# Kernel optimization log

Measured on AMD Instinct MI355X. Metric: run time of the kernel, lower is better.

Reference implementation:

```python
"""Interleaved hybrid backbone for a diffusion / flow-matching generator over latent tokens.

Layer i uses token mixer (i mod 2): 0 = bidirectional Conformer convolution module,
1 = bidirectional multi-scale retention (RetNet, chunkwise-recurrent form). Every layer is
followed by a dense SwiGLU FFN. All sub-layers are pre-RMSNorm with adaLN modulation
(shift, scale, gate from SiLU(c) for latent tokens, SiLU(c_ctx) for context tokens) and plain
residual adds; one final RMSNorm on the latent stream.

The context sequence is an un-noised prefix of the same trunk (same weights). Context tokens
read only context tokens; latent tokens read all context tokens and all latent tokens:
  * convolution module: context and latent are two separate sequences (zero padding each);
  * retention: one context scan per direction, and each latent scan starts from its own
    direction's final context state.

Inputs:  x (BATCH, SEQ, D_MODEL), c (BATCH, D_MODEL), ctx (BATCH, CTX_LEN, D_MODEL),
         c_ctx (D_MODEL,), plus per-layer parameters stacked along a leading layer axis.
Output:  latent stream (BATCH, SEQ, D_MODEL).
"""
import jax, jax.numpy as jnp
from jax import lax

D_MODEL = 1024
BATCH = 1
SEQ = 16384
DEPTH = 4

CTX_LEN = 256
GRID_W = 64
N_MIXERS = 2
CONV_KERNEL = 31
CONV_PAD = CONV_KERNEL // 2
RET_HEADS = 4
RET_DK = D_MODEL // RET_HEADS
RET_DV = 2 * RET_DK
RET_QK_W = RET_HEADS * RET_DK
RET_V_W = RET_HEADS * RET_DV
RET_IN_W = 2 * RET_QK_W + 3 * RET_V_W
RET_CHUNK = 128
ROPE_BASE = 10000.0
D_FF = -(-8 * D_MODEL // (3 * 256)) * 256
NORM_EPS = 1e-6
LN_EPS = 1e-5


def rms_norm(x, g):
    xf = x.astype(jnp.float32)
    y = xf * lax.rsqrt(jnp.mean(jnp.square(xf), axis=-1, keepdims=True) + NORM_EPS)
    return y.astype(x.dtype) * g


def layer_norm(x, g, b):
    xf = x.astype(jnp.float32)
    mu = jnp.mean(xf, axis=-1, keepdims=True)
    var = jnp.mean(jnp.square(xf - mu), axis=-1, keepdims=True)
    return ((xf - mu) * lax.rsqrt(var + LN_EPS)).astype(x.dtype) * g + b


def swiglu(h, w_in, w_out):
    gt, up = jnp.split(h @ w_in, 2, axis=-1)
    return (jax.nn.silu(gt) * up) @ w_out


def conv_module(h, pw1_w, pw1_b, dw_w, dw_b, ln_g, ln_b, pw2_w, pw2_b):
    """Conformer convolution module on one sequence h (B, T, D)."""
    a, gt = jnp.split(h @ pw1_w + pw1_b, 2, axis=-1)
    u = a * jax.nn.sigmoid(gt)
    u = lax.conv_general_dilated(
        u, dw_w[:, None, :].astype(u.dtype), window_strides=(1,),
        padding=[(CONV_PAD, CONV_PAD)], dimension_numbers=("NWC", "WIO", "NWC"),
        feature_group_count=D_MODEL) + dw_b
    u = jax.nn.silu(layer_norm(u, ln_g, ln_b))
    return u @ pw2_w + pw2_b


def axial_rope(n_rows):
    """2D axial rotary tables (T, RET_DK): first half of dims rotates by row, second by column."""
    row = jnp.repeat(jnp.arange(n_rows, dtype=jnp.float32), GRID_W)
    col = jnp.tile(jnp.arange(GRID_W, dtype=jnp.float32), n_rows)
    quarter = RET_DK // 4
    inv = ROPE_BASE ** (-jnp.arange(quarter, dtype=jnp.float32) / quarter)
    ar = row[:, None] * inv
    ac = col[:, None] * inv
    ang = jnp.concatenate([ar, ar, ac, ac], axis=-1)
    return jnp.cos(ang), jnp.sin(ang)


def apply_rope(t, cos, sin):
    r1, r2, c1, c2 = jnp.split(t, 4, axis=-1)
    rot = jnp.concatenate([-r2, r1, -c2, c1], axis=-1)
    return t * cos[None, :, None, :].astype(t.dtype) + rot * sin[None, :, None, :].astype(t.dtype)


def retention_scan(q, k, v, gamma, state0):
    """Chunkwise-recurrent retention. q, k: (B, H, T, DK); v: (B, H, T, DV); gamma: (H,);
    state0: (B, H, DK, DV) float32. Returns outputs (B, H, T, DV) float32 and final state."""
    b, h, t, _ = q.shape
    n = t // RET_CHUNK

    def chunks(a):
        return jnp.moveaxis(a.astype(jnp.float32).reshape(b, h, n, RET_CHUNK, a.shape[-1]), 2, 0)

    log_g = jnp.log(gamma.astype(jnp.float32))
    idx = jnp.arange(RET_CHUNK, dtype=jnp.float32)
    rel = idx[:, None] - idx[None, :]
    decay_intra = jnp.where(rel >= 0, jnp.exp(jnp.maximum(rel, 0.0)[None] * log_g[:, None, None]), 0.0)
    q_decay = jnp.exp((idx + 1.0)[None, :] * log_g[:, None])
    k_decay = jnp.exp((RET_CHUNK - 1.0 - idx)[None, :] * log_g[:, None])
    chunk_decay = jnp.exp(RET_CHUNK * log_g)[:, None, None]

    def step(state, qkv):
        qc, kc, vc = qkv
        scores = jnp.einsum('bhid,bhjd->bhij', qc, kc) * decay_intra
        out = (jnp.einsum('bhij,bhjv->bhiv', scores, vc)
               + jnp.einsum('bhid,bhdv->bhiv', qc, state) * q_decay[None, :, :, None])
        state = state * chunk_decay + jnp.einsum('bhjd,bhjv->bhdv', kc * k_decay[None, :, :, None], vc)
        return state, out

    state, out = lax.scan(step, state0, (chunks(q), chunks(k), chunks(v)))
    out = jnp.moveaxis(out, 0, 2).reshape(b, h, t, -1)
    return out, state


def head_norm(y):
    y = y * lax.rsqrt(jnp.mean(jnp.square(y), axis=-1, keepdims=True) + NORM_EPS)
    b, h, t, dv = y.shape
    return y.transpose(0, 2, 1, 3).reshape(b, t, h * dv)


def retention_mixer(h_lat, h_ctx, w_in, log2_eps, w_out, cos, sin, need_ctx_out):
    """Bidirectional multi-scale retention with context prefix state carry-over."""
    gamma = 1.0 - jnp.exp2(log2_eps.astype(jnp.float32))

    def project(h, rope):
        b, t, _ = h.shape
        q, k, v, gf, gb = jnp.split(
            h @ w_in, [RET_QK_W, 2 * RET_QK_W, 2 * RET_QK_W + RET_V_W, 2 * RET_QK_W + 2 * RET_V_W], axis=-1)
        q = q.reshape(b, t, RET_HEADS, RET_DK)
        k = k.reshape(b, t, RET_HEADS, RET_DK)
        if rope:
            q = apply_rope(q, cos, sin)
            k = apply_rope(k, cos, sin)
        k = k * (RET_DK ** -0.5)
        v = v.reshape(b, t, RET_HEADS, RET_DV)
        heads = lambda a: a.transpose(0, 2, 1, 3)
        return heads(q), heads(k), heads(v), gf, gb

    flip = lambda a: jnp.flip(a, axis=2)
    q_c, k_c, v_c, gf_c, gb_c = project(h_ctx, False)
    q_l, k_l, v_l, gf_l, gb_l = project(h_lat, True)
    zero = jnp.zeros((h_lat.shape[0], RET_HEADS, RET_DK, RET_DV), jnp.float32)

    yf_c, s_f = retention_scan(q_c, k_c, v_c, gamma[0], zero)
    yb_c, s_b = retention_scan(flip(q_c), flip(k_c), flip(v_c), gamma[1], zero)
    yf_l, _ = retention_scan(q_l, k_l, v_l, gamma[0], s_f)
    yb_l, _ = retention_scan(flip(q_l), flip(k_l), flip(v_l), gamma[1], s_b)

    def merge(yf, yb, gf, gb):
        y = jax.nn.silu(gf) * head_norm(yf).astype(gf.dtype) + jax.nn.silu(gb) * head_norm(yb).astype(gb.dtype)
        return y @ w_out

    out_lat = merge(yf_l, flip(yb_l), gf_l, gb_l)
    out_ctx = merge(yf_c, flip(yb_c), gf_c, gb_c) if need_ctx_out else None
    return out_lat, out_ctx


def setup_inputs(seed: int = 0) -> dict:
    key = jax.random.key(seed)
    ks = jax.random.split(key, 24)
    n_conv = (DEPTH + N_MIXERS - 1) // N_MIXERS
    n_ret = DEPTH // N_MIXERS
    nrm = lambda k, shape, fan_in, s=1.0: jax.random.normal(k, shape, jnp.float32) * (s * fan_in ** -0.5)
    gain = lambda k, shape: 1.0 + 0.02 * jax.random.normal(k, shape, jnp.float32)
    bias = lambda k, shape: 0.02 * jax.random.normal(k, shape, jnp.float32)
    log2_eps = (-5.0 - jnp.arange(RET_HEADS, dtype=jnp.float32))[None, None, :] \
        + 0.1 * jax.random.normal(ks[17], (n_ret, 2, RET_HEADS), jnp.float32)
    return {
        "x": jax.random.normal(ks[0], (BATCH, SEQ, D_MODEL), jnp.float32),
        "c": jax.random.normal(ks[1], (BATCH, D_MODEL), jnp.float32),
        "ctx": jax.random.normal(ks[2], (BATCH, CTX_LEN, D_MODEL), jnp.float32),
        "c_ctx": jax.random.normal(ks[3], (D_MODEL,), jnp.float32),
        "mod_w": nrm(ks[4], (DEPTH, D_MODEL, 6 * D_MODEL), D_MODEL, 0.5),
        "mod_b": bias(ks[5], (DEPTH, 6 * D_MODEL)),
        "norm1_g": gain(ks[6], (DEPTH, D_MODEL)),
        "norm2_g": gain(ks[7], (DEPTH, D_MODEL)),
        "conv_pw1_w": nrm(ks[8], (n_conv, D_MODEL, 2 * D_MODEL), D_MODEL),
        "conv_pw1_b": bias(ks[9], (n_conv, 2 * D_MODEL)),
        "conv_dw_w": nrm(ks[10], (n_conv, CONV_KERNEL, D_MODEL), CONV_KERNEL),
        "conv_dw_b": bias(ks[11], (n_conv, D_MODEL)),
        "conv_ln_g": gain(ks[12], (n_conv, D_MODEL)),
        "conv_ln_b": bias(ks[13], (n_conv, D_MODEL)),
        "conv_pw2_w": nrm(ks[14], (n_conv, D_MODEL, D_MODEL), D_MODEL),
        "conv_pw2_b": bias(ks[15], (n_conv, D_MODEL)),
        "ret_w_in": nrm(ks[16], (n_ret, D_MODEL, RET_IN_W), D_MODEL),
        "ret_log2_eps": log2_eps,
        "ret_w_out": nrm(ks[18], (n_ret, RET_V_W, D_MODEL), RET_V_W),
        "ffn_w_in": nrm(ks[19], (DEPTH, D_MODEL, 2 * D_FF), D_MODEL),
        "ffn_w_out": nrm(ks[20], (DEPTH, D_FF, D_MODEL), D_FF),
        "final_norm_g": gain(ks[21], (D_MODEL,)),
    }


def reference(x, c, ctx, c_ctx, mod_w, mod_b, norm1_g, norm2_g,
              conv_pw1_w, conv_pw1_b, conv_dw_w, conv_dw_b, conv_ln_g, conv_ln_b, conv_pw2_w, conv_pw2_b,
              ret_w_in, ret_log2_eps, ret_w_out, ffn_w_in, ffn_w_out, final_norm_g):
    n_tok = x.shape[1]
    ROWS = n_tok // GRID_W
    cos, sin = axial_rope(ROWS)
    silu_c = jax.nn.silu(c)[:, None, :]
    silu_cc = jax.nn.silu(c_ctx)
    ctx_s = ctx

    for i in range(DEPTH):
        last = i == DEPTH - 1
        j = i // N_MIXERS
        m_lat = jnp.split(silu_c @ mod_w[i] + mod_b[i], 6, axis=-1)
        m_ctx = jnp.split(silu_cc @ mod_w[i] + mod_b[i], 6, axis=-1)
        h_lat = rms_norm(x, norm1_g[i]) * (1 + m_lat[1]) + m_lat[0]

        if i % N_MIXERS == 0:
            conv_args = (conv_pw1_w[j], conv_pw1_b[j], conv_dw_w[j], conv_dw_b[j],
                         conv_ln_g[j], conv_ln_b[j], conv_pw2_w[j], conv_pw2_b[j])
            y_lat = conv_module(h_lat, *conv_args)
            if not last:
                h_ctx = rms_norm(ctx_s, norm1_g[i]) * (1 + m_ctx[1]) + m_ctx[0]
                y_ctx = conv_module(h_ctx, *conv_args)
        else:
            h_ctx = rms_norm(ctx_s, norm1_g[i]) * (1 + m_ctx[1]) + m_ctx[0]
            y_lat, y_ctx = retention_mixer(h_lat, h_ctx, ret_w_in[j], ret_log2_eps[j], ret_w_out[j],
                                           cos, sin, not last)

        x = x + m_lat[2] * y_lat
        x = x + m_lat[5] * swiglu(rms_norm(x, norm2_g[i]) * (1 + m_lat[4]) + m_lat[3], ffn_w_in[i], ffn_w_out[i])
        if not last:
            ctx_s = ctx_s + m_ctx[2] * y_ctx
            ctx_s = ctx_s + m_ctx[5] * swiglu(rms_norm(ctx_s, norm2_g[i]) * (1 + m_ctx[4]) + m_ctx[3],
                                              ffn_w_in[i], ffn_w_out[i])

    return rms_norm(x, final_norm_g)
```

## Files before the change

### kernel.hip

```cpp
#include <hip/hip_runtime.h>
#include <cstdio>
#include <cstdint>
#include <utility>

#ifndef ONE_LAUNCH
#define ONE_LAUNCH 1
#endif

typedef unsigned short bf16_t;
typedef short bf16x8 __attribute__((ext_vector_type(8)));
typedef float f32x4 __attribute__((ext_vector_type(4)));
typedef float f32x2 __attribute__((ext_vector_type(2)));
typedef unsigned u32x2 __attribute__((ext_vector_type(2)));
typedef unsigned u32x4 __attribute__((ext_vector_type(4)));
typedef __bf16 bf16x2_t __attribute__((ext_vector_type(2)));
typedef short s16x4 __attribute__((ext_vector_type(4)));
#define LAS __attribute__((address_space(3)))

constexpr int D = 1024, T = 16384, TC = 256, R = T + TC, NH = 4, DK = 256, DV = 512, QKW = 1024, VW = 2048, INW = 8192, DFF = 2816, FF2 = 5632, CK = 31, DEPTH = 4;
constexpr int NSLOT = 33;
constexpr float NORM_EPS = 1e-6f, LN_EPS = 1e-5f;

constexpr size_t MiB = 1u << 20, KiB = 1u << 10;
constexpr size_t WS_CTL = 0, CTL_ZERO_BYTES = 1 * MiB;
// ... 32 lines not shown
    v += __builtin_bit_cast(float, __builtin_amdgcn_update_dpp(0, __builtin_bit_cast(int, v), 0x141, 0xF, 0xF, false));
    v += __builtin_bit_cast(float, __builtin_amdgcn_update_dpp(0, __builtin_bit_cast(int, v), 0x140, 0xF, 0xF, false));
    v += __builtin_bit_cast(float, __builtin_amdgcn_update_dpp(0, __builtin_bit_cast(int, v), 0x142, 0xA, 0xF, false));
    v += __builtin_bit_cast(float, __builtin_amdgcn_update_dpp(0, __builtin_bit_cast(int, v), 0x143, 0xC, 0xF, false));
    return v;
}
__device__ __forceinline__ int perm_glu(int n, int H) { if (n < H) return 32 * (n >> 4) + (n & 15); const int n2 = n - H; return 32 * (n2 >> 4) + 16 + (n2 & 15); }
__device__ __forceinline__ int perm_win(int n) {
    if (n >= 2 * QKW) return n;
    const int part = n >> 10, hn = n & 1023, h = hn >> 8, d = hn & 255, quarter = d >> 6, idx = d & 63;
    const int Gp = (quarter >> 1) * 4 + (idx >> 4), i = (quarter & 1) * 16 + (idx & 15);
    return part * 1024 + h * 256 + 32 * Gp + i;
}
__device__ __forceinline__ int perm_any(int mode, int n, int H) { return mode == 0 ? n : (mode == 1 ? perm_glu(n, H) : perm_win(n)); }

struct Args { const float* in[22]; float* out; unsigned char* ws; int ph_lo, ph_hi; };

struct Ctx {
    LAS unsigned char* lds;
    int tid, lane, wave, G, bid;
    const float* const* in; float* out; unsigned char* ws;
};

template <int VSILU>
__device__ __forceinline__ void gemv2_unit(Ctx& C, const float* W, int N, int n0, const float* v0, const float* v1, const float* bias, float* o0, float* o1, int pmode, int H) {
    LAS float* red = (LAS float*)C.lds;
    const int c4 = C.tid & 15, ks = C.tid >> 4;
    f32x4 a0 = {0.f, 0.f, 0.f, 0.f}, a1 = {0.f, 0.f, 0.f, 0.f};
#pragma unroll 8
    for (int i = 0; i < 32; ++i) {
        const int k = ks * 32 + i;
        const f32x4 w = *(const f32x4*)(W + (size_t)k * N + n0 + 4 * c4);
        float x0 = v0[k], x1 = v1[k];
        if (VSILU) { x0 = siluf(x0); x1 = siluf(x1); }
        a0 += w * x0; a1 += w * x1;
    }
#pragma unroll
    for (int e = 0; e < 4; ++e) { red[(ks * 2 + 0) * 64 + 4 * c4 + e] = a0[e]; red[(ks * 2 + 1) * 64 + 4 * c4 + e] = a1[e]; }
    __syncthreads();
    if (C.tid < 128) {
        const int s = C.tid >> 6, col = C.tid & 63; float sum = 0.f;
#pragma unroll 8
        for (int k2 = 0; k2 < 32; ++k2) sum += red[(k2 * 2 + s) * 64 + col];
        const int n = n0 + col; if (bias) sum += bias[n];
        (s ? o1 : o0)[perm_any(pmode, n, H)] = sum;
    }
// ... 284 lines not shown
    E0 e; int col_base;
    __device__ __forceinline__ void operator()(const pg8::f32x4 (&acc)[2][2][4][2], const pg8::Unit& u, int wr, int wc, int fr, int fq) const {
#pragma unroll
        for (int ai = 0; ai < 2; ++ai)
#pragma unroll
            for (int m = 0; m < 4; ++m) {
                const int row = u.pm * 256 + ai * 128 + wr * 64 + m * 16 + fr;
                const float rs = e.row_begin(row, fq);
                float ss = 0.f;
#pragma unroll
                for (int bj = 0; bj < 2; ++bj) ss += e.item(row, col_base + u.pn * 256 + bj * 128 + wc * 32 + 4 * fq, acc[ai][bj][m][0], acc[ai][bj][m][1], rs);
                if constexpr (E0::STATS) { ss += __shfl_xor(ss, 16); ss += __shfl_xor(ss, 32); if (fq == 0) e.stats[(size_t)row * 16 + (col_base >> 6) + u.pn * 4 + wc] = ss; }
            }
    }
};
struct EpiResBig {
    static constexpr bool PERM = false, AFTER_DRAIN = false;
    EpiRes e;
    __device__ __forceinline__ void operator()(const pg8::f32x4 (&acc)[2][2][4][2], const pg8::Unit& u, int wr, int wc, int fr, int fq) const {
        const float* mg = (const float*)e.ws + e.mgoff; const float* sn = (const float*)e.ws + e.snoff;
        bf16_t* xs = (bf16_t*)(e.ws + WS_XS);
        const int colb = u.pn * 256 + wc * 32 + 4 * fq;
#pragma unroll
        for (int ai = 0; ai < 2; ++ai) {
            const int rowb = u.pm * 256 + ai * 128 + wr * 64 + fr;
            f32x4 xo[4][2][2];
#pragma unroll
            for (int m = 0; m < 4; ++m)
#pragma unroll
                for (int bj = 0; bj < 2; ++bj)
#pragma unroll
                    for (int hl = 0; hl < 2; ++hl) xo[m][bj][hl] = *(const f32x4*)(e.xin + (size_t)(rowb + 16 * m) * 1024 + colb + 128 * bj + 16 * hl);
#pragma unroll
            for (int m = 0; m < 4; ++m) {
                const int row = rowb + 16 * m; float ss = 0.f;
#pragma unroll
                for (int bj = 0; bj < 2; ++bj)
#pragma unroll
                    for (int hl = 0; hl < 2; ++hl) {
                        const int c = colb + 128 * bj + 16 * hl;
                        const f32x4 m4 = *(const f32x4*)(mg + c);
                        f32x4 b4 = {0.f, 0.f, 0.f, 0.f}; if (e.bias) b4 = *(const f32x4*)(e.bias + c);
                        const f32x4 xn = xo[m][bj][hl] + m4 * (acc[ai][bj][m][hl] + b4);
                        *(f32x4*)(e.xl + (size_t)row * 1024 + c) = xn;
                        ss += (xn[0] * xn[0] + xn[1] * xn[1]) + (xn[2] * xn[2] + xn[3] * xn[3]);
                        if (e.snoff >= 0) { const f32x4 s4 = *(const f32x4*)(sn + c); u32x2 w; w.x = pk2(xn[0] * s4[0], xn[1] * s4[1]); w.y = pk2(xn[2] * s4[2], xn[3] * s4[3]);
                            *(u32x2*)(xs + (size_t)row * 1024 + c) = w; }
                    }
                ss += __shfl_xor(ss, 16); ss += __shfl_xor(ss, 32); if (fq == 0) e.stats[(size_t)row * 16 + u.pn * 4 + wc] = ss;
            }
        }
    }
};
struct EpiVt {
    static constexpr bool PERM = false, AFTER_DRAIN = false;
    unsigned char* ws; int cvoff;
    __device__ __forceinline__ void operator()(const pg8::f32x4 (&acc)[2][2][4][2], const pg8::Unit& u, int wr, int wc, int fr, int fq) const {
        bf16_t* vt = (bf16_t*)(ws + WS_VT);
#pragma unroll
        for (int ai = 0; ai < 2; ++ai)
#pragma unroll
            for (int m = 0; m < 4; ++m) {
                const int rowb = u.pm * 256 + ai * 128 + wr * 64 + m * 16;
                const float rsl = row_rs((const float*)(ws + WS_STATS), rowb + fr, fq);
                float rsv[4];
#pragma unroll
// ... 46 lines not shown
                for (int n = 0; n < 2; ++n) xch[(wc * 4 + bj * 2 + n) * 64 + C.lane] = acc[bj][n];
        }
        __syncthreads();
        if (kh == 0) {
#pragma unroll
            for (int bj = 0; bj < 2; ++bj)
#pragma unroll
                for (int n = 0; n < 2; ++n) acc[bj][n] += xch[(wc * 4 + bj * 2 + n) * 64 + C.lane];
            const int row = row0 + fr;
            const float rs = E.row_begin(row, fq);
            float ss = 0.f;
#pragma unroll
            for (int bj = 0; bj < 2; ++bj) ss += E.item(row, col0 + 128 * bj + 32 * wc + 4 * fq, acc[bj][0], acc[bj][1], rs);
            if constexpr (Epi::STATS) { ss += __shfl_xor(ss, 16); ss += __shfl_xor(ss, 32); if (fq == 0) E.stats[(size_t)row * 16 + un * 4 + wc] = ss; }
        }
        __syncthreads();
    }
}
template <class E0>
__device__ __forceinline__ void gemm_both(Ctx& C, const bf16_t* A, const bf16_t* Bt, int Mbig, int N, int K, const E0& E, int ctx_n_lo, int ctx_n_hi, int nb_lo = 0, int nb_hi = -1) {
    if (nb_hi < 0) nb_hi = N / 256;
    { pg8::Gemm g{A, Bt + (size_t)nb_lo * 256 * K, Mbig, (nb_hi - nb_lo) * 256, K}; pg8::StaticOrder S; S.init(Mbig, (nb_hi - nb_lo) * 256, C.G, C.bid); EpiAdapt<E0> EA{E, nb_lo * 256};
      pg8::gemm_phase<EpiAdapt<E0>, pg8::StaticOrder, true, true>(C.lds, g, S, EA); }
    if (Mbig < R && ctx_n_hi > ctx_n_lo) { __syncthreads(); sgemm_small(C, A, Bt, T, R - T, N, K, E, ctx_n_lo, ctx_n_hi); }
}
__device__ __forceinline__ void dwconv_phase(Ctx& C, int j) {
    const bf16_t* U = (const bf16_t*)(C.ws + WS_U); bf16_t* A2 = (bf16_t*)(C.ws + WS_A2);
    const float* dww = C.in[10] + (size_t)j * CK * 1024; const float* dwb = C.in[11] + j * 1024; const float* lng = C.in[12] + j * 1024; const float* lnb = C.in[13] + j * 1024;
    constexpr int TT = 33, NR = TT + 30;
    LAS unsigned char* tile = C.lds; LAS float* part = (LAS float*)(C.lds + NR * 2048);
    const int tid = C.tid;
    constexpr int NUL = (T + TT - 1) / TT, NUC = (TC + TT - 1) / TT;
    f32x2 wt[CK];
#pragma unroll
    for (int jt = 0; jt < CK; ++jt) wt[jt] = *(const f32x2*)(dww + jt * 1024 + 2 * tid);
    const f32x2 b2 = *(const f32x2*)(dwb + 2 * tid), g2 = *(const f32x2*)(lng + 2 * tid), bb2 = *(const f32x2*)(lnb + 2 * tid);
    for (int u = C.bid; u < NUL + NUC; u += C.G) {
        const bool lat = u < NUL; const int base = lat ? 0 : T, n = lat ? T : TC, t0 = TT * (lat ? u : u - NUL);
        const int nv = (n - t0) < TT ? (n - t0) : TT;
        for (int idx = tid; idx < NR * 128; idx += 512) {
            const int rr = idx >> 7, ch = idx & 127, tt = t0 - 15 + rr;
            u32x4 v = {0u, 0u, 0u, 0u};
            if (tt >= 0 && tt < n) v = *(const u32x4*)(U + (size_t)(base + tt) * 1024 + ch * 8);
            *(LAS u32x4*)(tile + rr * 2048 + ch * 16) = v;
        }
        __syncthreads();
        f32x2 o[TT];
// ... 90 lines not shown
#pragma unroll
                for (int nt = 0; nt < 2; ++nt) { const int vr = 32 * nh + 16 * nt + fr;
                    const unsigned va = sl + (unsigned)(voff[nt] + (((4 * ks + fq) ^ (vr & 15)) << 4));
                    asm volatile("ds_read_b128 %0, %1" : "=v"(vfr[ks][nt]) : "v"(va)); }
            }
            asm volatile("s_waitcnt lgkmcnt(0)" : "+v"(klo[0]), "+v"(klo[1]), "+v"(klo[2]), "+v"(klo[3]), "+v"(khi[0]), "+v"(khi[1]), "+v"(khi[2]), "+v"(khi[3]) :: "memory");
            asm volatile("" : "+v"(vfr[0][0]), "+v"(vfr[0][1]), "+v"(vfr[1][0]), "+v"(vfr[1][1]), "+v"(vfr[2][0]), "+v"(vfr[2][1]), "+v"(vfr[3][0]), "+v"(vfr[3][1]));
            __builtin_amdgcn_sched_barrier(0);
#pragma unroll
            for (int ks = 0; ks < 4; ++ks) {
                u32x4 pk;
                pk.x = pk2(bflo(klo[ks].x) * kd[ks][0], bfhi(klo[ks].x) * kd[ks][1]);
                pk.y = pk2(bflo(klo[ks].y) * kd[ks][2], bfhi(klo[ks].y) * kd[ks][3]);
                pk.z = pk2(bflo(khi[ks].x) * kd[ks][4], bfhi(khi[ks].x) * kd[ks][5]);
                pk.w = pk2(bflo(khi[ks].y) * kd[ks][6], bfhi(khi[ks].y) * kd[ks][7]);
                const bf16x8 af = __builtin_bit_cast(bf16x8, pk);
#pragma unroll
                for (int nt = 0; nt < 2; ++nt) acc[nt] = __builtin_amdgcn_mfma_f32_16x16x32_bf16(af, __builtin_bit_cast(bf16x8, vfr[ks][nt]), acc[nt], 0, 0, 0);
            }
        }
        asm volatile("s_waitcnt vmcnt(0)" ::: "memory");
        __syncthreads();
#undef SCAN_DMA
    }
}

template <int MT, int PV = 0>
__device__ __forceinline__ void readout_units(Ctx& C, int j) {
    const bf16_t* Q = (const bf16_t*)(C.ws + WS_Q); const bf16_t* Kb = (const bf16_t*)(C.ws + WS_K); const bf16_t* Vt = (const bf16_t*)(C.ws + WS_VT);
    const bf16_t* Scp = (const bf16_t*)(C.ws + WS_SCP); bf16_t* GF = (bf16_t*)(C.ws + WS_GF); const bf16_t* GB = (const bf16_t*)(C.ws + WS_GB);
    constexpr int QP = 264, PP = 136;
    constexpr int NROW = 16 * MT;
    LAS bf16_t* Qs = (LAS bf16_t*)C.lds;
    LAS bf16_t* P = (LAS bf16_t*)(C.lds + NROW * QP * 2);
    LAS float* red = (LAS float*)(C.lds + NROW * QP * 2 + NROW * PP * 2);
    const int w = C.wave, tid = C.tid;
    const int nunits = MT == 8 ? 512 : 32;
    for (int u0 = (MT == 8 ? C.bid : C.G - 1 - C.bid); u0 < nunits; u0 += C.G) {
        int h, b, sb = 0;
        if (MT != 8) { h = u0 & 3; sb = (u0 >> 2) & 3; b = 128 + (u0 >> 4); }
        else if (C.G == 256) { const int r = u0 >> 8, x = u0 & 7, idx = (u0 & 255) >> 3, grp = r * 64 + x * 8 + (idx >> 2); h = grp & 3; b = (grp >> 2) * 4 + (idx & 3); }
        else { h = u0 & 3; b = u0 >> 2; }
        const bool lat = b < 128; const int base = lat ? 0 : T, nb = lat ? 128 : 2, bl = lat ? b : b - 128;
        const int g = bl >> 2, slot = lat ? g : 32;
        const int gend = (4 * (g + 1) < nb ? 4 * (g + 1) : nb);
        const int i0 = base + 128 * bl + NROW * sb, il0 = 128 * bl + NROW * sb;
// ... 197 lines not shown
    }
    prep_layer(C, 0, 3, 0);
}
__device__ __forceinline__ void phase_final(Ctx& C) {
    const float* stats = (const float*)(C.ws + WS_STATS);
    for (int row = C.bid * 8 + C.wave; row < T; row += C.G * 8) {
        float s = C.lane < 16 ? stats[(size_t)row * 16 + C.lane] : 0.f;
#pragma unroll
        for (int off = 1; off < 64; off <<= 1) s += __shfl_xor(s, off);
        const float r = 1.0f / sqrtf(s * (1.f / 1024.f) + NORM_EPS);
        float* xr = C.out + (size_t)row * 1024;
#pragma unroll
        for (int jj = 0; jj < 4; ++jj) { const int k = 4 * C.lane + 256 * jj; const f32x4 v = *(const f32x4*)(xr + k), g = *(const f32x4*)(C.in[21] + k); *(f32x4*)(xr + k) = v * r * g; }
    }
}

constexpr int NPHASE = 31;
__device__ __forceinline__ void run_phase(Ctx& C, int ph) {
    const int i = (ph - 2) / 7, sub = (ph - 2) % 7, j = i >> 1; const bool conv = (i & 1) == 0;
    const bool last = i == DEPTH - 1;
    float* stats = (float*)(C.ws + WS_STATS);
    const bf16_t* xs = (const bf16_t*)(C.ws + WS_XS);
    constexpr int F_MODV = (int)(WS_MODV / 4), F_S1 = (int)(WS_S1 / 4), F_S2 = (int)(WS_S2 / 4), F_CVA = (int)(WS_CVA / 4), F_CVF = (int)(WS_CVF / 4);
    if (sub == 1) {
        if (conv) { EpiGLU E{C.ws, F_CVA + (i * 2) * 8192, 8192, (int)WS_U, 1024, 0, stats}; gemm_both(C, xs, (const bf16_t*)(C.ws + WS_WA), T, 2048, 1024, E, 0, 8); }
        else {
            EpiWin E{C.ws, F_CVA + (i * 2) * 8192, stats};
            const bf16_t* WA = (const bf16_t*)(C.ws + WS_WA);
            gemm_both(C, xs, WA, T, 8192, 1024, E, 0, 0, 0, 8);
            { pg8::Gemm g{xs, WA + (size_t)2048 * 1024, T, 2048, 1024}; pg8::StaticOrder S; S.init(T, 2048, C.G, C.bid); EpiVt EV{C.ws, F_CVA + (i * 2) * 8192};
              pg8::gemm_phase<EpiVt, pg8::StaticOrder, true, true, true>(C.lds, g, S, EV); }
            gemm_both(C, xs, WA, T, 8192, 1024, E, last ? 4 : 0, last ? 16 : 32, 16, 32);
        }
    } else if (sub == 5) {
        EpiGLU E{C.ws, F_CVF + (i * 2) * FF2, FF2, (int)WS_H, DFF, 1, stats}; gemm_both(C, xs, (const bf16_t*)(C.ws + WS_WF1), last ? T : R, FF2, 1024, E, 0, 0);
        if (!last) { __syncthreads(); prep_layer(C, i + 1, 1, C.G == 256 ? 150 : 0); }
    } else {
        const bool f2 = sub == 6;
        const int mgoff = F_MODV + (i * 2) * 6144 + (f2 ? 5120 : 2048);
        const int snoff = f2 ? (last ? -1 : F_S1 + ((i + 1) * 2) * 1024) : F_S2 + (i * 2) * 1024;
        const float* bias = (!f2 && conv) ? C.in[15] + j * 1024 : nullptr;
        const bf16_t* A = (const bf16_t*)(C.ws + (f2 ? WS_H : (conv ? WS_A2 : WS_GF)));
        const bf16_t* Bt = (const bf16_t*)(C.ws + (f2 ? WS_WF2 : WS_WA2));
        const int K = f2 ? DFF : (conv ? 1024 : 2048);
        const bool first = (i == 0 && !f2);
        EpiRes E{C.ws, C.out, first ? C.in[0] : (const float*)C.out, first ? C.in[2] : (const float*)(C.ws + WS_XCTX), bias, mgoff, snoff, stats};
        { pg8::Gemm g{A, Bt, T, 1024, K}; pg8::StaticOrder S; S.init(T, 1024, C.G, C.bid); EpiResBig EB{E};
          pg8::gemm_phase<EpiResBig, pg8::StaticOrder, true, true>(C.lds, g, S, EB); }
        if (!last) { __syncthreads(); sgemm_small(C, A, Bt, T, R - T, 1024, K, E, 0, 4); }
    }
}

#define XB_TMO      128
#define XB_XCNT(j)  (256  + 64 * (j))
#define XB_XSUB(j)  (1280 + 64 * (j))
#define XB_XGEN(j)  (2304 + 64 * (j))
#define XB_TOP      3328
#define XB_TOPGEN   3392
#define XCD_BAR_WORDS 3456
#define XB_SPIN_CAP (1u << 20)
__device__ __forceinline__ unsigned xb_ld(unsigned* p)              { return __hip_atomic_load(p, __ATOMIC_RELAXED, __HIP_MEMORY_SCOPE_AGENT); }
__device__ __forceinline__ unsigned xb_add(unsigned* p, unsigned v) { return __hip_atomic_fetch_add(p, v, __ATOMIC_RELAXED, __HIP_MEMORY_SCOPE_AGENT); }
__device__ __forceinline__ unsigned xb_xcc_id() { return (unsigned)__builtin_amdgcn_s_getreg((3 << 11) | 20) & 0xFu; }
#define XB_SPIN(cond, bar) do { unsigned _sp = 0; while (cond) { __builtin_amdgcn_s_sleep(1); \
    if ((++_sp & 255u) == 0u) { if (xb_ld(&(bar)[XB_TMO])) break; if (_sp > XB_SPIN_CAP) { atomicAdd(&(bar)[XB_TMO], 1u); break; } } } } while (0)
struct XcdBarrier { unsigned* bar; unsigned x; volatile LAS unsigned* st; };
__device__ __forceinline__ XcdBarrier xcd_barrier_post(unsigned* bar, volatile LAS unsigned* st) {
    XcdBarrier b; b.bar = bar; b.x = xb_xcc_id(); b.st = st;
    if (threadIdx.x == 0) (void)xb_add(&bar[XB_XCNT(b.x)], 1u);
    return b;
}
__device__ __forceinline__ void xcd_barrier_complete(unsigned* bar, unsigned x, unsigned& nloc, unsigned& nx) {
// ... 29 lines not shown
            __builtin_amdgcn_fence(__ATOMIC_ACQUIRE, "agent");
            xb_add(&bar[XB_XGEN(b.x)], 1u);
            asm volatile("s_waitcnt vmcnt(0)" ::: "memory");
        } else {
            XB_SPIN(xb_ld(&bar[XB_XGEN(b.x)]) == gen, bar);
            __builtin_amdgcn_fence(__ATOMIC_ACQUIRE, "agent");
            asm volatile("s_waitcnt vmcnt(0)" ::: "memory");
        }
    }
    __syncthreads();
}
constexpr int MISC_OFF = 131072 + 320;
constexpr int CW_BAR = 4096;

#ifndef PROBE_DUP
#define PROBE_DUP 0
#endif
#if ONE_LAUNCH
template <int PH> __device__ __forceinline__ void phase_body(Ctx& C) {
    constexpr int i = (PH - 2) / 7, sub = (PH - 2) % 7, j = i >> 1; constexpr bool conv = (i & 1) == 0;
    if (PH == 0) phase_p0(C);
    else if (PH == 1) phase_p1(C);
    else if (PH == 30) phase_final(C);
    else if (sub == 0) { }
    else if (sub == 2) { if (i > 0) { prep_layer(C, i, 2, 0); __syncthreads(); } if (conv) dwconv_phase(C, j); else scan_phase(C, j); }
    else if (sub == 3) readout_phase(C, j, i == DEPTH - 1);
    else run_phase(C, PH);
}
template <int PH> __device__ __forceinline__ void one_phase(Ctx& C, const Args& args, const XcdBarrier& bar) {
    if (PH < args.ph_lo || PH >= args.ph_hi) return;
    constexpr int i = (PH - 2) / 7, sub = (PH - 2) % 7; constexpr bool conv = (i & 1) == 0;
    if (PH >= 2 && PH < 30) { if (sub == 0) return; if (sub == 3 && conv) return; }
    if (PH > args.ph_lo) xcd_barrier(bar);
    phase_body<PH>(C);
    constexpr bool dup = ((PH >= 2 && PH < 30) && (((PROBE_DUP & 1) && (sub == 1 || sub == 5)) || ((PROBE_DUP & 2) && sub == 2 && !conv) || ((PROBE_DUP & 4) && sub == 2 && conv) || ((PROBE_DUP & 8) && sub == 0))) || ((PROBE_DUP & 16) && PH < 2);
    if constexpr (dup) { xcd_barrier(bar); phase_body<PH>(C); }
}
template <int... PHS> __device__ __forceinline__ void all_phases(Ctx& C, const Args& args, const XcdBarrier& bar, std::integer_sequence<int, PHS...>) { (one_phase<PHS>(C, args, bar), ...); }
__global__ void __launch_bounds__(512, 2) mega_kernel(Args args) {
    extern __shared__ __attribute__((aligned(16))) unsigned char lds_raw[];
    Ctx C;
    C.lds = (LAS unsigned char*)lds_raw; C.tid = threadIdx.x; C.lane = C.tid & 63; C.wave = __builtin_amdgcn_readfirstlane(C.tid >> 6); C.G = gridDim.x; C.bid = blockIdx.x;
    C.in = args.in; C.out = args.out; C.ws = args.ws;
    volatile LAS unsigned* MISC = (volatile LAS unsigned*)(C.lds + MISC_OFF);
    if (C.tid < 32) MISC[C.tid] = 0u;
    __syncthreads();
    XcdBarrier bar = xcd_barrier_post((unsigned*)(C.ws + WS_CTL) + CW_BAR, MISC + 8);
    all_phases(C, args, bar, std::make_integer_sequence<int, NPHASE>{});
}

#endif
template <int KIND>
__global__ void __launch_bounds__(512, 2) phase_kernel(Args args) {
    extern __shared__ __attribute__((aligned(16))) unsigned char lds_raw[];
    Ctx C;
    C.lds = (LAS unsigned char*)lds_raw; C.tid = threadIdx.x; C.lane = C.tid & 63; C.wave = __builtin_amdgcn_readfirstlane(C.tid >> 6); C.G = gridDim.x; C.bid = blockIdx.x;
    C.in = args.in; C.out = args.out; C.ws = args.ws;
    const int ph = args.ph_lo;
    if (KIND == 0) phase_p0(C);
    else if (KIND == 1) phase_p1(C);
    else if (KIND == 30) phase_final(C);
    else {
        const int i = (ph - 2) / 7, j = i >> 1; const bool conv = (i & 1) == 0;
        if (KIND == 2) { }
        else if (KIND == 4) { if (i > 0) { prep_layer(C, i, 2, 0); __syncthreads(); } if (conv) dwconv_phase(C, j); else scan_phase(C, j); }
        else if (KIND == 5) readout_phase(C, j, i == DEPTH - 1);
        else run_phase(C, ph);
    }
}

#ifndef PROBE_RD
#define PROBE_RD 0
#endif
#if PROBE_RD
__global__ void __launch_bounds__(512, 2) probe_read_kernel(Args args) {
    extern __shared__ __attribute__((aligned(16))) unsigned char lds_raw[];
    Ctx C;
    C.lds = (LAS unsigned char*)lds_raw; C.tid = threadIdx.x; C.lane = C.tid & 63; C.wave = __builtin_amdgcn_readfirstlane(C.tid >> 6); C.G = gridDim.x; C.bid = blockIdx.x;
    C.in = args.in; C.out = args.out; C.ws = args.ws;
    readout_phase<PROBE_RD>(C, 1, true);
}
#endif
extern "C" void kernel_launch(void* const* d_in, const int* in_sizes, int n_in, void* d_out, int out_size, void* d_ws, size_t ws_size, hipStream_t stream) {
    static int grid = 0;
    if (grid == 0) {
        if (n_in != 22 || out_size != T * D || ws_size < WS_END + (PROBE_RD ? 20 * MiB : 0)) { fprintf(stderr, "kernel_launch: unexpected problem (n_in %d out %d ws %zu, need %zu)\n", n_in, out_size, ws_size, (size_t)WS_END); grid = -1; return; }
        int dev = 0, cus = 0;
        if (hipGetDevice(&dev) != hipSuccess || hipDeviceGetAttribute(&cus, hipDeviceAttributeMultiprocessorCount, dev) != hipSuccess) { grid = -1; return; }
        bool ok = true;
        ok &= hipFuncSetAttribute((const void*)phase_kernel<0>, hipFuncAttributeMaxDynamicSharedMemorySize, LDS_BYTES) == hipSuccess;
        ok &= hipFuncSetAttribute((const void*)phase_kernel<1>, hipFuncAttributeMaxDynamicSharedMemorySize, LDS_BYTES) == hipSuccess;
        ok &= hipFuncSetAttribute((const void*)phase_kernel<2>, hipFuncAttributeMaxDynamicSharedMemorySize, LDS_BYTES) == hipSuccess;
        ok &= hipFuncSetAttribute((const void*)phase_kernel<3>, hipFuncAttributeMaxDynamicSharedMemorySize, LDS_BYTES) == hipSuccess;
        ok &= hipFuncSetAttribute((const void*)phase_kernel<4>, hipFuncAttributeMaxDynamicSharedMemorySize, LDS_BYTES) == hipSuccess;
        ok &= hipFuncSetAttribute((const void*)phase_kernel<5>, hipFuncAttributeMaxDynamicSharedMemorySize, LDS_BYTES) == hipSuccess;
        ok &= hipFuncSetAttribute((const void*)phase_kernel<30>, hipFuncAttributeMaxDynamicSharedMemorySize, LDS_BYTES) == hipSuccess;
#if ONE_LAUNCH
        ok &= hipFuncSetAttribute((const void*)mega_kernel, hipFuncAttributeMaxDynamicSharedMemorySize, LDS_BYTES) == hipSuccess;
#endif
        if (!ok) { fprintf(stderr, "kernel_launch: hipFuncSetAttribute failed\n"); grid = -1; return; }
        grid = cus > 0 ? cus : 256;
    }
    if (grid < 0) return;
    Args a{};
    for (int i = 0; i < 22; ++i) a.in[i] = (const float*)d_in[i];
    a.out = (float*)d_out; a.ws = (unsigned char*)d_ws;
#if ONE_LAUNCH
    if (hipMemsetAsync((char*)d_ws + WS_CTL, 0, 65536, stream) != hipSuccess) { fprintf(stderr, "kernel_launch: memset failed\n"); return; }
    a.ph_lo = 0; a.ph_hi = NPHASE;
    hipLaunchKernelGGL(mega_kernel, dim3(grid), dim3(512), LDS_BYTES, stream, a);
    return;
#endif
    for (int ph = 0; ph < NPHASE; ++ph) {
        const int i = (ph - 2) / 7, sub = (ph - 2) % 7;
        if (ph >= 2 && ph < 30) { if (sub == 0) continue; if (sub == 3 && (i & 1) == 0) continue; }
        a.ph_lo = ph; a.ph_hi = ph + 1;
        const dim3 g(grid), b(512);
        if (ph == 0) hipLaunchKernelGGL(phase_kernel<0>, g, b, LDS_BYTES, stream, a);
        else if (ph == 1) hipLaunchKernelGGL(phase_kernel<1>, g, b, LDS_BYTES, stream, a);
        else if (ph == 30) hipLaunchKernelGGL(phase_kernel<30>, g, b, LDS_BYTES, stream, a);
        else if (sub == 0) hipLaunchKernelGGL(phase_kernel<2>, g, b, LDS_BYTES, stream, a);
        else if (sub == 2) hipLaunchKernelGGL(phase_kernel<4>, g, b, LDS_BYTES, stream, a);
        else if (sub == 3) hipLaunchKernelGGL(phase_kernel<5>, g, b, LDS_BYTES, stream, a);
        else hipLaunchKernelGGL(phase_kernel<3>, g, b, LDS_BYTES, stream, a);
#ifdef PROBE_G
        if (ph == 30) { Args a2 = a; a2.ph_lo = PROBE_G; a2.ph_hi = PROBE_G + 1; hipLaunchKernelGGL(phase_kernel<3>, g, b, LDS_BYTES, stream, a2); }
#endif
#if PROBE_RD
        if (ph == 30) { hipFuncSetAttribute((const void*)probe_read_kernel, hipFuncAttributeMaxDynamicSharedMemorySize, LDS_BYTES); hipLaunchKernelGGL(probe_read_kernel, g, b, LDS_BYTES, stream, a); }
#endif
        {   const bool conv = (i & 1) == 0;
            const bool dup = ((ph >= 2 && ph < 30) && (((PROBE_DUP & 1) && (sub == 1 || sub == 5)) || ((PROBE_DUP & 2) && sub == 2 && !conv) || ((PROBE_DUP & 4) && sub == 2 && conv) || ((PROBE_DUP & 8) && sub == 0))) || ((PROBE_DUP & 16) && ph < 2);
            if (dup) {
                if (ph == 0) hipLaunchKernelGGL(phase_kernel<0>, g, b, LDS_BYTES, stream, a);
                else if (ph == 1) hipLaunchKernelGGL(phase_kernel<1>, g, b, LDS_BYTES, stream, a);
                else if (sub == 0) hipLaunchKernelGGL(phase_kernel<2>, g, b, LDS_BYTES, stream, a);
                else if (sub == 2) hipLaunchKernelGGL(phase_kernel<4>, g, b, LDS_BYTES, stream, a);
                else hipLaunchKernelGGL(phase_kernel<3>, g, b, LDS_BYTES, stream, a);
            } }
    }
}
```

Measured before the change: 3.582 ms.

## Replace sequential retention scan with parallel chunk-state GEMM plus prefix pass

```diff
diff --git a/kernel.hip b/kernel.hip
--- a/kernel.hip
+++ b/kernel.hip
@@ -78,6 +78,10 @@
     const float* const* in; float* out; unsigned char* ws;
 };
 
+__device__ __forceinline__ void relane(Ctx& C) {
+    int wv = C.wave; asm volatile("" : "+s"(wv)); int ln = (int)__builtin_amdgcn_mbcnt_hi(~0u, __builtin_amdgcn_mbcnt_lo(~0u, 0u)); asm volatile("" : "+v"(ln));
+    C.wave = wv; C.lane = ln; C.tid = wv * 64 + ln;
+}
 template <int VSILU>
 __device__ __forceinline__ void gemv2_unit(Ctx& C, const float* W, int N, int n0, const float* v0, const float* v1, const float* bias, float* o0, float* o1, int pmode, int H) {
     LAS float* red = (LAS float*)C.lds;
@@ -408,17 +412,18 @@
         bf16_t* xs = (bf16_t*)(e.ws + WS_XS);
         const int colb = u.pn * 256 + wc * 32 + 4 * fq;
 #pragma unroll
-        for (int ai = 0; ai < 2; ++ai) {
-            const int rowb = u.pm * 256 + ai * 128 + wr * 64 + fr;
-            f32x4 xo[4][2][2];
-#pragma unroll
-            for (int m = 0; m < 4; ++m)
+        for (int aq = 0; aq < 4; ++aq) {
+            const int ai = aq >> 1, mh = aq & 1;
+            const int rowb = u.pm * 256 + ai * 128 + wr * 64 + fr + 32 * mh;
+            f32x4 xo[2][2][2];
+#pragma unroll
+            for (int m = 0; m < 2; ++m)
 #pragma unroll
                 for (int bj = 0; bj < 2; ++bj)
 #pragma unroll
                     for (int hl = 0; hl < 2; ++hl) xo[m][bj][hl] = *(const f32x4*)(e.xin + (size_t)(rowb + 16 * m) * 1024 + colb + 128 * bj + 16 * hl);
 #pragma unroll
-            for (int m = 0; m < 4; ++m) {
+            for (int m = 0; m < 2; ++m) {
                 const int row = rowb + 16 * m; float ss = 0.f;
 #pragma unroll
                 for (int bj = 0; bj < 2; ++bj)
@@ -427,7 +432,7 @@
                         const int c = colb + 128 * bj + 16 * hl;
                         const f32x4 m4 = *(const f32x4*)(mg + c);
                         f32x4 b4 = {0.f, 0.f, 0.f, 0.f}; if (e.bias) b4 = *(const f32x4*)(e.bias + c);
-                        const f32x4 xn = xo[m][bj][hl] + m4 * (acc[ai][bj][m][hl] + b4);
+                        const f32x4 xn = xo[m][bj][hl] + m4 * (acc[ai][bj][2 * mh + m][hl] + b4);
                         *(f32x4*)(e.xl + (size_t)row * 1024 + c) = xn;
                         ss += (xn[0] * xn[0] + xn[1] * xn[1]) + (xn[2] * xn[2] + xn[3] * xn[3]);
                         if (e.snoff >= 0) { const f32x4 s4 = *(const f32x4*)(sn + c); u32x2 w; w.x = pk2(xn[0] * s4[0], xn[1] * s4[1]); w.y = pk2(xn[2] * s4[2], xn[3] * s4[3]);
@@ -520,7 +525,7 @@
     if (nb_hi < 0) nb_hi = N / 256;
     { pg8::Gemm g{A, Bt + (size_t)nb_lo * 256 * K, Mbig, (nb_hi - nb_lo) * 256, K}; pg8::StaticOrder S; S.init(Mbig, (nb_hi - nb_lo) * 256, C.G, C.bid); EpiAdapt<E0> EA{E, nb_lo * 256};
       pg8::gemm_phase<EpiAdapt<E0>, pg8::StaticOrder, true, true>(C.lds, g, S, EA); }
-    if (Mbig < R && ctx_n_hi > ctx_n_lo) { __syncthreads(); sgemm_small(C, A, Bt, T, R - T, N, K, E, ctx_n_lo, ctx_n_hi); }
+    if (Mbig < R && ctx_n_hi > ctx_n_lo) { __syncthreads(); relane(C); sgemm_small(C, A, Bt, T, R - T, N, K, E, ctx_n_lo, ctx_n_hi); }
 }
 __device__ __forceinline__ void dwconv_phase(Ctx& C, int j) {
     const bf16_t* U = (const bf16_t*)(C.ws + WS_U); bf16_t* A2 = (bf16_t*)(C.ws + WS_A2);
@@ -657,6 +662,133 @@
         asm volatile("s_waitcnt vmcnt(0)" ::: "memory");
         __syncthreads();
 #undef SCAN_DMA
+    }
+}
+
+__device__ __forceinline__ void ugemm_phase(Ctx& C, int j) {
+    const bf16_t* Kb = (const bf16_t*)(C.ws + WS_K); const bf16_t* Vt = (const bf16_t*)(C.ws + WS_VT); bf16_t* Scp = (bf16_t*)(C.ws + WS_SCP);
+    constexpr int SLOT = 65536;
+    const int fr = C.lane & 15, fq = C.lane >> 4, w = C.wave, lane = C.lane;
+    const int wm = w >> 1, wn = w & 1;
+    const unsigned lds0 = (unsigned)(size_t)C.lds;
+    for (int it0 = 0; it0 < 3; ++it0) {
+        int set, sub;
+        if (it0 < 2) { const int x = C.bid & 7, ii = (C.bid & 255) >> 3; if (C.G != 256 && C.bid >= 256) break; set = it0 * 64 + x * 8 + (ii >> 2); sub = ii & 3; if (C.G != 256) { const int itx = it0 * 256 + C.bid; set = itx >> 2; sub = itx & 3; } }
+        else { const int k = C.G - 1 - C.bid; if (k >= 16) break; set = 128 + (k >> 2); sub = k & 3; }
+        const int slot = set >> 2, h = set & 3, dir = sub >> 1, dvh = sub & 1;
+        const int ntok = slot < 32 ? 512 : 256, tokb = slot < 32 ? 512 * slot : T, nst = ntok / 64;
+        const float gam = 1.0f - exp2f(C.in[17][(j * 2 + dir) * 4 + h]); const float L = log2f(gam);
+        unsigned ksrc[4], vsrc[4];
+#pragma unroll
+        for (int p = 0; p < 4; ++p) {
+            const int kr = 2 * (4 * w + p) + (lane >> 5), kpos = lane & 31, kc = kpos ^ ((((kr & 3) | (((kr >> 3) & 1) << 2))) << 1);
+            ksrc[p] = (unsigned)((tokb + kr) * 1024 + h * 256 + 8 * kc);
+            const int vr = 8 * (4 * w + p) + (lane >> 3), vpos = lane & 7, vc = vpos ^ ((vr >> 1) & 7);
+            vsrc[p] = (unsigned)((h * 512 + 256 * dvh + vr) * R + tokb + 8 * vc);
+        }
+#define UG_DMA(st) do { const int s_ = (st) < nst ? (st) : nst - 1; LAS unsigned char* sl_ = C.lds + ((st) & 1) * SLOT + (4 * w) * 1024; \
+        _Pragma("unroll") for (int p = 0; p < 4; ++p) { \
+            __builtin_amdgcn_global_load_lds((const unsigned*)(Kb + (ksrc[p] + (unsigned)(64 * s_ * 1024))), (LAS unsigned*)(sl_ + p * 1024), 16, 0, 0); \
+            __builtin_amdgcn_global_load_lds((const unsigned*)(Vt + (vsrc[p] + (unsigned)(64 * s_))), (LAS unsigned*)(sl_ + 32768 + p * 1024), 16, 0, 0); } } while (0)
+        const int trq = fr >> 2, trp = fr & 3;
+        const int row0 = 8 * fq + trq;
+        const unsigned a0 = (unsigned)(row0 * 512 + (((8 * wm + (trp >> 1)) ^ ((((row0 & 3) | (((row0 >> 3) & 1) << 2))) << 1)) << 4) + 8 * (trp & 1));
+        const unsigned boff0 = (unsigned)(32768 + (128 * wn + fr) * 128);
+        float kd[8];
+#pragma unroll
+        for (int e = 0; e < 8; ++e) { const int tl = 8 * fq + e; kd[e] = exp2f(L * (float)(dir == 0 ? 31 - tl : tl)); }
+        const float kstep = exp2f(L * 32.f);
+        f32x4 acc[4][8];
+#pragma unroll
+        for (int mt = 0; mt < 4; ++mt)
+#pragma unroll
+            for (int nt = 0; nt < 8; ++nt) acc[mt][nt] = (f32x4){0.f, 0.f, 0.f, 0.f};
+        __syncthreads();
+        UG_DMA(0);
+#pragma unroll 1
+        for (int st = 0; st < nst; ++st) {
+            asm volatile("s_waitcnt vmcnt(0)" ::: "memory");
+            __builtin_amdgcn_s_barrier(); asm volatile("" ::: "memory");
+            UG_DMA(st + 1);
+            const float sf0 = exp2f(L * (float)(dir == 0 ? ntok - 64 - 64 * st : 64 * st));
+            const unsigned sl = lds0 + (unsigned)((st & 1) * SLOT);
+#pragma unroll
+            for (int ks = 0; ks < 2; ++ks) {
+                const float sf = (dir == 0 ? (ks == 0 ? sf0 * kstep : sf0) : (ks == 0 ? sf0 : sf0 * kstep));
+                u32x2 alo[4], ahi[4]; u32x4 bfv[4];
+#pragma unroll
+                for (int mt = 0; mt < 4; ++mt) {
+                    const unsigned aa = sl + (a0 ^ (unsigned)(mt << 5)) + (unsigned)(ks * 16384);
+                    asm volatile("ds_read_b64_tr_b16 %0, %1" : "=v"(alo[mt]) : "v"(aa));
+                    asm volatile("ds_read_b64_tr_b16 %0, %1 offset:2048" : "=v"(ahi[mt]) : "v"(aa));
+                }
+                const unsigned ba = sl + boff0 + (unsigned)((((4 * ks + fq) ^ ((fr >> 1) & 7))) << 4);
+#pragma unroll
+                for (int nt = 0; nt < 4; ++nt) asm volatile("ds_read_b128 %0, %1 offset:%c2" : "=v"(bfv[nt]) : "v"(ba), "i"(nt * 2048));
+                asm volatile("s_waitcnt lgkmcnt(0)" : "+v"(alo[0]), "+v"(alo[1]), "+v"(alo[2]), "+v"(alo[3]), "+v"(ahi[0]), "+v"(ahi[1]), "+v"(ahi[2]), "+v"(ahi[3]) :: "memory");
+                asm volatile("" : "+v"(bfv[0]), "+v"(bfv[1]), "+v"(bfv[2]), "+v"(bfv[3]));
+                __builtin_amdgcn_sched_barrier(0);
+                bf16x8 af[4];
+#pragma unroll
+                for (int mt = 0; mt < 4; ++mt) {
+                    u32x4 pk;
+                    pk.x = pk2(bflo(alo[mt].x) * (kd[0] * sf), bfhi(alo[mt].x) * (kd[1] * sf));
+                    pk.y = pk2(bflo(alo[mt].y) * (kd[2] * sf), bfhi(alo[mt].y) * (kd[3] * sf));
+                    pk.z = pk2(bflo(ahi[mt].x) * (kd[4] * sf), bfhi(ahi[mt].x) * (kd[5] * sf));
+                    pk.w = pk2(bflo(ahi[mt].y) * (kd[6] * sf), bfhi(ahi[mt].y) * (kd[7] * sf));
+                    af[mt] = __builtin_bit_cast(bf16x8, pk);
+                }
+#pragma unroll
+                for (int mt = 0; mt < 4; ++mt)
+#pragma unroll
+                    for (int nt = 0; nt < 4; ++nt) acc[mt][nt] = __builtin_amdgcn_mfma_f32_16x16x32_bf16(af[mt], __builtin_bit_cast(bf16x8, bfv[nt]), acc[mt][nt], 0, 0, 0);
+                __builtin_amdgcn_sched_barrier(0);
+#pragma unroll
+                for (int nt = 0; nt < 4; ++nt) asm volatile("ds_read_b128 %0, %1 offset:%c2" : "=v"(bfv[nt]) : "v"(ba), "i"((nt + 4) * 2048));
+                asm volatile("s_waitcnt lgkmcnt(0)" : "+v"(bfv[0]), "+v"(bfv[1]), "+v"(bfv[2]), "+v"(bfv[3]) :: "memory");
+                __builtin_amdgcn_sched_barrier(0);
+#pragma unroll
+                for (int mt = 0; mt < 4; ++mt)
+#pragma unroll
+                    for (int nt = 0; nt < 4; ++nt) acc[mt][nt + 4] = __builtin_amdgcn_mfma_f32_16x16x32_bf16(af[mt], __builtin_bit_cast(bf16x8, bfv[nt]), acc[mt][nt + 4], 0, 0, 0);
+            }
+        }
+        asm volatile("s_waitcnt vmcnt(0)" ::: "memory");
+        bf16_t* sp = Scp + ((size_t)((slot * 4 + h) * 2 + dir) * 512) * 256;
+#pragma unroll
+        for (int nt = 0; nt < 8; ++nt) {
+            bf16_t* rowp = sp + (size_t)(256 * dvh + 128 * wn + 16 * nt + fr) * 256 + 64 * wm + 4 * fq;
+#pragma unroll
+            for (int mt = 0; mt < 4; ++mt) { u32x2 wv; wv.x = pk2(acc[mt][nt][0], acc[mt][nt][1]); wv.y = pk2(acc[mt][nt][2], acc[mt][nt][3]); *(u32x2*)(rowp + 16 * mt) = wv; }
+        }
+        __syncthreads();
+#undef UG_DMA
+    }
+}
+__device__ __forceinline__ void prefix_phase(Ctx& C, int j) {
+    bf16_t* Scp = (bf16_t*)(C.ws + WS_SCP);
+    constexpr size_t SSTR = (size_t)8 * 512 * 256;
+    for (int idx = C.bid * 512 + C.tid; idx < 8 * 512 * 32; idx += C.G * 512) {
+        const int hd = idx >> 14, h = hd >> 1, dir = hd & 1;
+        const float gam = 1.0f - exp2f(C.in[17][(j * 2 + dir) * 4 + h]); const float cdec = exp2f(log2f(gam) * 512.f);
+        bf16_t* p = Scp + (size_t)idx * 8;
+        const u32x4 raw = *(const u32x4*)(p + 32 * SSTR);
+        float s[8] = {bflo(raw.x), bfhi(raw.x), bflo(raw.y), bfhi(raw.y), bflo(raw.z), bfhi(raw.z), bflo(raw.w), bfhi(raw.w)};
+        *(u32x4*)(p + 32 * SSTR) = (u32x4){0u, 0u, 0u, 0u};
+#pragma unroll 1
+        for (int qb = 0; qb < 4; ++qb) {
+            u32x4 u[8];
+#pragma unroll
+            for (int q = 0; q < 8; ++q) { const int g = dir == 0 ? 8 * qb + q : 31 - (8 * qb + q); u[q] = *(const u32x4*)(p + (size_t)g * SSTR); }
+#pragma unroll
+            for (int q = 0; q < 8; ++q) {
+                const int g = dir == 0 ? 8 * qb + q : 31 - (8 * qb + q);
+                u32x4 o; o.x = pk2(s[0], s[1]); o.y = pk2(s[2], s[3]); o.z = pk2(s[4], s[5]); o.w = pk2(s[6], s[7]);
+                *(u32x4*)(p + (size_t)g * SSTR) = o;
+                s[0] = s[0] * cdec + bflo(u[q].x); s[1] = s[1] * cdec + bfhi(u[q].x); s[2] = s[2] * cdec + bflo(u[q].y); s[3] = s[3] * cdec + bfhi(u[q].y);
+                s[4] = s[4] * cdec + bflo(u[q].z); s[5] = s[5] * cdec + bfhi(u[q].z); s[6] = s[6] * cdec + bflo(u[q].w); s[7] = s[7] * cdec + bfhi(u[q].w);
+            }
+        }
     }
 }
 
@@ -900,7 +1032,7 @@
     float* stats = (float*)(C.ws + WS_STATS);
     const bf16_t* xs = (const bf16_t*)(C.ws + WS_XS);
     constexpr int F_MODV = (int)(WS_MODV / 4), F_S1 = (int)(WS_S1 / 4), F_S2 = (int)(WS_S2 / 4), F_CVA = (int)(WS_CVA / 4), F_CVF = (int)(WS_CVF / 4);
-    if (sub == 1) {
+    if (sub == 0) {
         if (conv) { EpiGLU E{C.ws, F_CVA + (i * 2) * 8192, 8192, (int)WS_U, 1024, 0, stats}; gemm_both(C, xs, (const bf16_t*)(C.ws + WS_WA), T, 2048, 1024, E, 0, 8); }
         else {
             EpiWin E{C.ws, F_CVA + (i * 2) * 8192, stats};
@@ -912,7 +1044,7 @@
         }
     } else if (sub == 5) {
         EpiGLU E{C.ws, F_CVF + (i * 2) * FF2, FF2, (int)WS_H, DFF, 1, stats}; gemm_both(C, xs, (const bf16_t*)(C.ws + WS_WF1), last ? T : R, FF2, 1024, E, 0, 0);
-        if (!last) { __syncthreads(); prep_layer(C, i + 1, 1, C.G == 256 ? 150 : 0); }
+        if (!last) { __syncthreads(); relane(C); prep_layer(C, i + 1, 1, C.G == 256 ? 150 : 0); }
     } else {
         const bool f2 = sub == 6;
         const int mgoff = F_MODV + (i * 2) * 6144 + (f2 ? 5120 : 2048);
@@ -925,7 +1057,7 @@
         EpiRes E{C.ws, C.out, first ? C.in[0] : (const float*)C.out, first ? C.in[2] : (const float*)(C.ws + WS_XCTX), bias, mgoff, snoff, stats};
         { pg8::Gemm g{A, Bt, T, 1024, K}; pg8::StaticOrder S; S.init(T, 1024, C.G, C.bid); EpiResBig EB{E};
           pg8::gemm_phase<EpiResBig, pg8::StaticOrder, true, true>(C.lds, g, S, EB); }
-        if (!last) { __syncthreads(); sgemm_small(C, A, Bt, T, R - T, 1024, K, E, 0, 4); }
+        if (!last) { __syncthreads(); relane(C); sgemm_small(C, A, Bt, T, R - T, 1024, K, E, 0, 4); }
     }
 }
 
@@ -1001,18 +1133,19 @@
     if (PH == 0) phase_p0(C);
     else if (PH == 1) phase_p1(C);
     else if (PH == 30) phase_final(C);
-    else if (sub == 0) { }
-    else if (sub == 2) { if (i > 0) { prep_layer(C, i, 2, 0); __syncthreads(); } if (conv) dwconv_phase(C, j); else scan_phase(C, j); }
+    else if (sub == 1) { if (i > 0) { prep_layer(C, i, 2, 0); __syncthreads(); } if (conv) dwconv_phase(C, j); else ugemm_phase(C, j); }
+    else if (sub == 2) prefix_phase(C, j);
     else if (sub == 3) readout_phase(C, j, i == DEPTH - 1);
     else run_phase(C, PH);
 }
 template <int PH> __device__ __forceinline__ void one_phase(Ctx& C, const Args& args, const XcdBarrier& bar) {
     if (PH < args.ph_lo || PH >= args.ph_hi) return;
     constexpr int i = (PH - 2) / 7, sub = (PH - 2) % 7; constexpr bool conv = (i & 1) == 0;
-    if (PH >= 2 && PH < 30) { if (sub == 0) return; if (sub == 3 && conv) return; }
+    if (PH >= 2 && PH < 30) { if ((sub == 2 || sub == 3) && conv) return; }
     if (PH > args.ph_lo) xcd_barrier(bar);
+    relane(C);
     phase_body<PH>(C);
-    constexpr bool dup = ((PH >= 2 && PH < 30) && (((PROBE_DUP & 1) && (sub == 1 || sub == 5)) || ((PROBE_DUP & 2) && sub == 2 && !conv) || ((PROBE_DUP & 4) && sub == 2 && conv) || ((PROBE_DUP & 8) && sub == 0))) || ((PROBE_DUP & 16) && PH < 2);
+    constexpr bool dup = ((PH >= 2 && PH < 30) && (((PROBE_DUP & 1) && (sub == 0 || sub == 5)) || ((PROBE_DUP & 2) && sub == 1 && !conv) || ((PROBE_DUP & 4) && sub == 1 && conv))) || ((PROBE_DUP & 16) && PH < 2);
     if constexpr (dup) { xcd_barrier(bar); phase_body<PH>(C); }
 }
 template <int... PHS> __device__ __forceinline__ void all_phases(Ctx& C, const Args& args, const XcdBarrier& bar, std::integer_sequence<int, PHS...>) { (one_phase<PHS>(C, args, bar), ...); }
@@ -1029,6 +1162,7 @@
 }
 
 #endif
+#if !ONE_LAUNCH
 template <int KIND>
 __global__ void __launch_bounds__(512, 2) phase_kernel(Args args) {
     extern __shared__ __attribute__((aligned(16))) unsigned char lds_raw[];
@@ -1041,13 +1175,14 @@
     else if (KIND == 30) phase_final(C);
     else {
         const int i = (ph - 2) / 7, j = i >> 1; const bool conv = (i & 1) == 0;
-        if (KIND == 2) { }
-        else if (KIND == 4) { if (i > 0) { prep_layer(C, i, 2, 0); __syncthreads(); } if (conv) dwconv_phase(C, j); else scan_phase(C, j); }
+        if (KIND == 2) prefix_phase(C, j);
+        else if (KIND == 4) { if (i > 0) { prep_layer(C, i, 2, 0); __syncthreads(); } if (conv) dwconv_phase(C, j); else ugemm_phase(C, j); }
         else if (KIND == 5) readout_phase(C, j, i == DEPTH - 1);
         else run_phase(C, ph);
     }
 }
 
+#endif
 #ifndef PROBE_RD
 #define PROBE_RD 0
 #endif
@@ -1067,6 +1202,7 @@
         int dev = 0, cus = 0;
         if (hipGetDevice(&dev) != hipSuccess || hipDeviceGetAttribute(&cus, hipDeviceAttributeMultiprocessorCount, dev) != hipSuccess) { grid = -1; return; }
         bool ok = true;
+#if !ONE_LAUNCH
         ok &= hipFuncSetAttribute((const void*)phase_kernel<0>, hipFuncAttributeMaxDynamicSharedMemorySize, LDS_BYTES) == hipSuccess;
         ok &= hipFuncSetAttribute((const void*)phase_kernel<1>, hipFuncAttributeMaxDynamicSharedMemorySize, LDS_BYTES) == hipSuccess;
         ok &= hipFuncSetAttribute((const void*)phase_kernel<2>, hipFuncAttributeMaxDynamicSharedMemorySize, LDS_BYTES) == hipSuccess;
@@ -1074,6 +1210,7 @@
         ok &= hipFuncSetAttribute((const void*)phase_kernel<4>, hipFuncAttributeMaxDynamicSharedMemorySize, LDS_BYTES) == hipSuccess;
         ok &= hipFuncSetAttribute((const void*)phase_kernel<5>, hipFuncAttributeMaxDynamicSharedMemorySize, LDS_BYTES) == hipSuccess;
         ok &= hipFuncSetAttribute((const void*)phase_kernel<30>, hipFuncAttributeMaxDynamicSharedMemorySize, LDS_BYTES) == hipSuccess;
+#endif
 #if ONE_LAUNCH
         ok &= hipFuncSetAttribute((const void*)mega_kernel, hipFuncAttributeMaxDynamicSharedMemorySize, LDS_BYTES) == hipSuccess;
 #endif
@@ -1090,16 +1227,17 @@
     hipLaunchKernelGGL(mega_kernel, dim3(grid), dim3(512), LDS_BYTES, stream, a);
     return;
 #endif
+#if !ONE_LAUNCH
     for (int ph = 0; ph < NPHASE; ++ph) {
         const int i = (ph - 2) / 7, sub = (ph - 2) % 7;
-        if (ph >= 2 && ph < 30) { if (sub == 0) continue; if (sub == 3 && (i & 1) == 0) continue; }
+        if (ph >= 2 && ph < 30) { if ((sub == 2 || sub == 3) && (i & 1) == 0) continue; }
         a.ph_lo = ph; a.ph_hi = ph + 1;
         const dim3 g(grid), b(512);
         if (ph == 0) hipLaunchKernelGGL(phase_kernel<0>, g, b, LDS_BYTES, stream, a);
         else if (ph == 1) hipLaunchKernelGGL(phase_kernel<1>, g, b, LDS_BYTES, stream, a);
         else if (ph == 30) hipLaunchKernelGGL(phase_kernel<30>, g, b, LDS_BYTES, stream, a);
-        else if (sub == 0) hipLaunchKernelGGL(phase_kernel<2>, g, b, LDS_BYTES, stream, a);
-        else if (sub == 2) hipLaunchKernelGGL(phase_kernel<4>, g, b, LDS_BYTES, stream, a);
+        else if (sub == 2) hipLaunchKernelGGL(phase_kernel<2>, g, b, LDS_BYTES, stream, a);
+        else if (sub == 1) hipLaunchKernelGGL(phase_kernel<4>, g, b, LDS_BYTES, stream, a);
         else if (sub == 3) hipLaunchKernelGGL(phase_kernel<5>, g, b, LDS_BYTES, stream, a);
         else hipLaunchKernelGGL(phase_kernel<3>, g, b, LDS_BYTES, stream, a);
 #ifdef PROBE_G
@@ -1109,13 +1247,14 @@
         if (ph == 30) { hipFuncSetAttribute((const void*)probe_read_kernel, hipFuncAttributeMaxDynamicSharedMemorySize, LDS_BYTES); hipLaunchKernelGGL(probe_read_kernel, g, b, LDS_BYTES, stream, a); }
 #endif
         {   const bool conv = (i & 1) == 0;
-            const bool dup = ((ph >= 2 && ph < 30) && (((PROBE_DUP & 1) && (sub == 1 || sub == 5)) || ((PROBE_DUP & 2) && sub == 2 && !conv) || ((PROBE_DUP & 4) && sub == 2 && conv) || ((PROBE_DUP & 8) && sub == 0))) || ((PROBE_DUP & 16) && ph < 2);
+            const bool dup = ((ph >= 2 && ph < 30) && (((PROBE_DUP & 1) && (sub == 0 || sub == 5)) || ((PROBE_DUP & 2) && sub == 1 && !conv) || ((PROBE_DUP & 4) && sub == 1 && conv))) || ((PROBE_DUP & 16) && ph < 2);
             if (dup) {
                 if (ph == 0) hipLaunchKernelGGL(phase_kernel<0>, g, b, LDS_BYTES, stream, a);
                 else if (ph == 1) hipLaunchKernelGGL(phase_kernel<1>, g, b, LDS_BYTES, stream, a);
-                else if (sub == 0) hipLaunchKernelGGL(phase_kernel<2>, g, b, LDS_BYTES, stream, a);
-                else if (sub == 2) hipLaunchKernelGGL(phase_kernel<4>, g, b, LDS_BYTES, stream, a);
+                else if (sub == 2) hipLaunchKernelGGL(phase_kernel<2>, g, b, LDS_BYTES, stream, a);
+                else if (sub == 1) hipLaunchKernelGGL(phase_kernel<4>, g, b, LDS_BYTES, stream, a);
                 else hipLaunchKernelGGL(phase_kernel<3>, g, b, LDS_BYTES, stream, a);
             } }
     }
-}
+#endif
+}
```

After: 3.557 ms. Within noise of the previous version (-0.7%).
